# Kernel tuning notes

Hardware: AMD Instinct MI355X
Metric: run time of the kernel (lower is better)

The kernel has to match this reference:

```python
import math
import jax, jax.numpy as jnp
from jax import lax
import numpy as np

D_MODEL = 1024
BATCH = 32
SEQ = 256
DEPTH = 2
DEC_BATCH = 8
DEC_SEQ = 4096
PAST_LEN = 512

GRID_W = 64
N_BRANCH = 4
BRANCH_W = 256
CONV_W = 3
GQA_HEADS = 4
GQA_KV_HEADS = 2
GQA_GROUP = GQA_HEADS // GQA_KV_HEADS
GQA_HEAD_DIM = 64
RET_HEADS = 4
RET_KEY_DIM = 64
RET_VAL_DIM = 64
RET_CHUNK = 128
DIFF_HEADS = 4
DIFF_HEAD_DIM = 32
Q_BLOCK = 128
ROPE_THETA = 10000.0
EPS = 1e-6
GQA_Q_W = GQA_HEADS * GQA_HEAD_DIM
GQA_KV_W = GQA_KV_HEADS * GQA_HEAD_DIM
RET_QK_W = RET_HEADS * RET_KEY_DIM
RET_V_W = RET_HEADS * RET_VAL_DIM
DIFF_QK_W = DIFF_HEADS * 2 * DIFF_HEAD_DIM
DIFF_V_W = DIFF_HEADS * 2 * DIFF_HEAD_DIM
IN_WIDTHS = (
    BRANCH_W, BRANCH_W, BRANCH_W, BRANCH_W,
    GQA_Q_W, GQA_KV_W, GQA_KV_W, BRANCH_W,
    RET_QK_W, RET_QK_W, RET_V_W, BRANCH_W,
    DIFF_QK_W, DIFF_QK_W, DIFF_V_W, BRANCH_W,
)
IN_W = sum(IN_WIDTHS)


def split_points():
    return [int(s) for s in np.cumsum(IN_WIDTHS)[:-1]]


def rms_norm(x, gain=None):
    xf = x.astype(jnp.float32)
    y = xf * lax.rsqrt(jnp.mean(xf * xf, axis=-1, keepdims=True) + EPS)
    if gain is not None:
        y = y * gain.astype(jnp.float32)
    return y.astype(x.dtype)


def axial_rope_tables(n_tokens, head_dim):
    rows = n_tokens // GRID_W
    row = jnp.repeat(jnp.arange(rows, dtype=jnp.float32), GRID_W)
    col = jnp.tile(jnp.arange(GRID_W, dtype=jnp.float32), rows)
    n_axis = head_dim // 4
    inv_freq = ROPE_THETA ** (-jnp.arange(n_axis, dtype=jnp.float32) / n_axis)
    ang = jnp.concatenate([row[:, None] * inv_freq, col[:, None] * inv_freq], axis=-1)
    return jnp.cos(ang), jnp.sin(ang)


def apply_rope(x, cos, sin):
    half = x.shape[-1] // 2
    shape = (1, x.shape[1]) + (1,) * (x.ndim - 3) + (half,)
    cos = cos.reshape(shape).astype(x.dtype)
    sin = sin.reshape(shape).astype(x.dtype)
    x1, x2 = x[..., :half], x[..., half:]
    return jnp.concatenate([x1 * cos - x2 * sin, x1 * sin + x2 * cos], axis=-1)


def map_query_blocks(fn, q):
    B, T = q.shape[:2]
    nb = T // Q_BLOCK
    qb = jnp.moveaxis(q.reshape((B, nb, Q_BLOCK) + q.shape[2:]), 1, 0)
    out = lax.map(fn, qb)
    return jnp.moveaxis(out, 0, 1).reshape((B, T) + out.shape[3:])


def gqa_attention(q, k, v):
    scale = GQA_HEAD_DIM ** -0.5

    def block(qb):
        s = jnp.einsum("bqhgd,bshd->bhgqs", qb, k).astype(jnp.float32) * scale
        p = jax.nn.softmax(s, axis=-1).astype(v.dtype)
        return jnp.einsum("bhgqs,bshd->bqhgd", p, v)

    return map_query_blocks(block, q)


def diff_attention(q, k, v, lam):
    scale = DIFF_HEAD_DIM ** -0.5

    def block(qb):
        s = jnp.einsum("bqhcd,bshcd->bhcqs", qb, k).astype(jnp.float32) * scale
        p = jax.nn.softmax(s, axis=-1)
        a = (p[:, :, 0] - lam * p[:, :, 1]).astype(v.dtype)
        return jnp.einsum("bhqs,bshe->bqhe", a, v)

    return map_query_blocks(block, q)


def short_conv_mixer(b_gate, c_gate, u, conv_w):
    g = c_gate * u
    gp = jnp.pad(g, ((0, 0), (1, 1), (0, 0)))
    y = gp[:, :-2] * conv_w[0] + gp[:, 1:-1] * conv_w[1] + gp[:, 2:] * conv_w[2]
    return b_gate * y


def retention_chunkwise(q, k, v, log_gamma, s0):
    B, T, H, _ = q.shape
    dv = v.shape[-1]
    n_chunks = T // RET_CHUNK
    pos = jnp.arange(RET_CHUNK, dtype=jnp.float32)
    lg = log_gamma.astype(jnp.float32)
    rel = pos[:, None] - pos[None, :]
    decay_mask = jnp.where(rel >= 0, jnp.exp(lg[:, None, None] * jnp.maximum(rel, 0.0)), 0.0)
    q_decay = jnp.exp(lg[None, :] * (pos[:, None] + 1.0))
    k_decay = jnp.exp(lg[None, :] * (RET_CHUNK - 1.0 - pos[:, None]))
    chunk_decay = jnp.exp(lg * RET_CHUNK)

    def to_chunks(a):
        a = a.astype(jnp.float32)
        return jnp.moveaxis(a.reshape(B, n_chunks, RET_CHUNK, H, a.shape[-1]), 1, 0)

    def step(S, blk):
        qc, kc, vc = blk
        scores = jnp.einsum("bihd,bjhd->bhij", qc, kc) * decay_mask
        o = jnp.einsum("bhij,bjhe->bihe", scores, vc)
        o = o + jnp.einsum("bihd,bhde->bihe", qc, S) * q_decay[None, :, :, None]
        S = S * chunk_decay[None, :, None, None] + jnp.einsum(
            "bjhd,bjhe->bhde", kc * k_decay[None, :, :, None], vc)
        return S, o

    s_final, o = lax.scan(step, s0.astype(jnp.float32), (to_chunks(q), to_chunks(k), to_chunks(v)))
    o = jnp.moveaxis(o, 0, 1).reshape(B, T, H, dv)
    return o, s_final


def mixer_sublayer(h, p, lambda_init, rope_gqa, rope_diff, cached):
    latent = cached is not None
    B, T, _ = h.shape
    z = h @ p["w_in"]
    (a_bg, a_cg, a_in, a_gate, g_q, g_k, g_v, g_gate,
     r_q, r_k, r_v, r_gate, d_q, d_k, d_v, d_gate) = jnp.split(z, split_points(), axis=-1)

    y_a = short_conv_mixer(a_bg, a_cg, a_in, p["conv_w"])

    gq = rms_norm(g_q.reshape(B, T, GQA_KV_HEADS, GQA_GROUP, GQA_HEAD_DIM), p["gqa_q_gain"])
    gk = rms_norm(g_k.reshape(B, T, GQA_KV_HEADS, GQA_HEAD_DIM), p["gqa_k_gain"])
    gv = g_v.reshape(B, T, GQA_KV_HEADS, GQA_HEAD_DIM)
    if latent:
        gq = apply_rope(gq, *rope_gqa)
        gk_all = jnp.concatenate([cached[0].astype(gk.dtype), apply_rope(gk, *rope_gqa)], axis=1)
        gv_all = jnp.concatenate([cached[1].astype(gv.dtype), gv], axis=1)
    else:
        gk_all, gv_all = gk, gv
    y_b = gqa_attention(gq, gk_all, gv_all).reshape(B, T, GQA_Q_W)

    rq = r_q.reshape(B, T, RET_HEADS, RET_KEY_DIM)
    rk = r_k.reshape(B, T, RET_HEADS, RET_KEY_DIM) * (RET_KEY_DIM ** -0.5)
    rv = r_v.reshape(B, T, RET_HEADS, RET_VAL_DIM)
    log_g = jax.nn.log_sigmoid(p["ret_decay"].astype(jnp.float32))
    if latent:
        s_fwd, s_bwd = cached[4][:, 0], cached[4][:, 1]
    else:
        s_fwd = s_bwd = jnp.zeros((B, RET_HEADS, RET_KEY_DIM, RET_VAL_DIM), jnp.float32)
    o_f, sf_new = retention_chunkwise(rq, rk, rv, log_g[0], s_fwd)
    o_b, sb_new = retention_chunkwise(jnp.flip(rq, 1), jnp.flip(rk, 1), jnp.flip(rv, 1), log_g[1], s_bwd)
    o_r = (o_f + jnp.flip(o_b, 1)).astype(h.dtype)
    y_c = rms_norm(o_r).reshape(B, T, RET_V_W)

    dq = d_q.reshape(B, T, DIFF_HEADS, 2, DIFF_HEAD_DIM)
    dk = d_k.reshape(B, T, DIFF_HEADS, 2, DIFF_HEAD_DIM)
    dv = d_v.reshape(B, T, DIFF_HEADS, 2 * DIFF_HEAD_DIM)
    lam_p = p["diff_lambda"].astype(jnp.float32)
    lam = jnp.exp(jnp.sum(lam_p[0] * lam_p[1])) - jnp.exp(jnp.sum(lam_p[2] * lam_p[3])) + lambda_init
    if latent:
        dq = apply_rope(dq, *rope_diff)
        dk_all = jnp.concatenate([cached[2].astype(dk.dtype), apply_rope(dk, *rope_diff)], axis=1)
        dv_all = jnp.concatenate([cached[3].astype(dv.dtype), dv], axis=1)
    else:
        dk_all, dv_all = dk, dv
    o_d = diff_attention(dq, dk_all, dv_all, lam)
    y_d = (rms_norm(o_d, p["diff_norm_gain"]) * (1.0 - lambda_init)).reshape(B, T, DIFF_V_W)

    branches = (y_a * jax.nn.silu(a_gate), y_b * jax.nn.silu(g_gate),
                y_c * jax.nn.silu(r_gate), y_d * jax.nn.silu(d_gate))
    gates = jax.nn.sigmoid(h @ p["w_mgate"])
    merged = None
    for i, y in enumerate(branches):
        term = gates[..., i * D_MODEL:(i + 1) * D_MODEL] * (y @ p["w_branch"][i])
        merged = term if merged is None else merged + term
    out = merged @ p["w_out"]
    if latent:
        return out, None
    ret_state = jnp.stack([sf_new, sb_new], axis=1).astype(h.dtype)
    return out, (gk, gv, dk, dv, ret_state)


def adaln_params(cond, w_ada_l, b_ada_l):
    mod = jax.nn.silu(cond) @ w_ada_l + b_ada_l
    return jnp.split(mod, 3, axis=-1)


def setup_inputs(seed: int = 0) -> dict:
    key = jax.random.key(seed)
    ks = jax.random.split(key, 24)
    f32 = jnp.float32

    def nrm(k, shape, s):
        return s * jax.random.normal(k, shape, f32)

    ret_logit = jnp.log(2.0 ** (5.0 + jnp.arange(RET_HEADS, dtype=f32)) - 1.0)
    return {
        "x_prompt": nrm(ks[0], (BATCH, SEQ, D_MODEL), 1.0),
        "x_sample": nrm(ks[1], (DEC_BATCH, DEC_SEQ, D_MODEL), 1.0),
        "cache_gqa_k": nrm(ks[2], (DEC_BATCH, DEPTH, PAST_LEN, GQA_KV_HEADS, GQA_HEAD_DIM), 1.0),
        "cache_gqa_v": nrm(ks[3], (DEC_BATCH, DEPTH, PAST_LEN, GQA_KV_HEADS, GQA_HEAD_DIM), 1.0),
        "cache_diff_k": nrm(ks[4], (DEC_BATCH, DEPTH, PAST_LEN, DIFF_HEADS, 2, DIFF_HEAD_DIM), 1.0),
        "cache_diff_v": nrm(ks[5], (DEC_BATCH, DEPTH, PAST_LEN, DIFF_HEADS, 2 * DIFF_HEAD_DIM), 1.0),
        "state_ret": nrm(ks[6], (DEC_BATCH, DEPTH, 2, RET_HEADS, RET_KEY_DIM, RET_VAL_DIM), 0.5),
        "c": nrm(ks[7], (DEC_BATCH, D_MODEL), 1.0),
        "c_ctx": nrm(ks[8], (D_MODEL,), 1.0),
        "w_ada": nrm(ks[9], (DEPTH, D_MODEL, 3 * D_MODEL), 0.3 * D_MODEL ** -0.5),
        "b_ada": nrm(ks[10], (DEPTH, 3 * D_MODEL), 0.01),
        "norm_gain": 1.0 + nrm(ks[11], (DEPTH, D_MODEL), 0.05),
        "w_in": nrm(ks[12], (DEPTH, D_MODEL, IN_W), D_MODEL ** -0.5),
        "conv_w": nrm(ks[13], (DEPTH, CONV_W, BRANCH_W), CONV_W ** -0.5),
        "gqa_q_gain": 1.0 + nrm(ks[14], (DEPTH, GQA_HEAD_DIM), 0.05),
        "gqa_k_gain": 1.0 + nrm(ks[15], (DEPTH, GQA_HEAD_DIM), 0.05),
        "ret_decay": ret_logit + nrm(ks[16], (DEPTH, 2, RET_HEADS), 0.1),
        "diff_lambda": nrm(ks[17], (DEPTH, 4, DIFF_HEAD_DIM), 0.1),
        "diff_norm_gain": 1.0 + nrm(ks[18], (DEPTH, 2 * DIFF_HEAD_DIM), 0.05),
        "w_branch": nrm(ks[19], (DEPTH, N_BRANCH, BRANCH_W, D_MODEL), BRANCH_W ** -0.5),
        "w_mgate": nrm(ks[20], (DEPTH, D_MODEL, N_BRANCH * D_MODEL), D_MODEL ** -0.5),
        "w_out": nrm(ks[21], (DEPTH, D_MODEL, D_MODEL), D_MODEL ** -0.5),
        "final_gain": 1.0 + nrm(ks[22], (D_MODEL,), 0.05),
    }


def reference(x_prompt, x_sample, cache_gqa_k, cache_gqa_v, cache_diff_k, cache_diff_v, state_ret,
              c, c_ctx, w_ada, b_ada, norm_gain, w_in, conv_w, gqa_q_gain, gqa_k_gain, ret_decay,
              diff_lambda, diff_norm_gain, w_branch, w_mgate, w_out, final_gain):
    n_lat = x_sample.shape[1]
    rope_gqa = axial_rope_tables(n_lat, GQA_HEAD_DIM)
    rope_diff = axial_rope_tables(n_lat, DIFF_HEAD_DIM)
    xp, xs = x_prompt, x_sample
    ctx_lists = ([], [], [], [], [])
    for l in range(DEPTH):
# ... rest of the reference not shown
```

## Files before the change

### kernel.hip

```cpp
#include <hip/hip_runtime.h>
#include <hip/hip_bf16.h>
#include <hip/hip_cooperative_groups.h>
#include <cstdio>
namespace cg = cooperative_groups;

typedef unsigned short u16;
using bf16x8 = __attribute__((ext_vector_type(8))) short;
using f32x16 = __attribute__((ext_vector_type(16))) float;
using u32x4 = __attribute__((ext_vector_type(4))) unsigned;
using u32x2 = __attribute__((ext_vector_type(2))) unsigned;

#define DI __device__ __forceinline__
#define MFMA32(a, b, c) __builtin_amdgcn_mfma_f32_32x32x16_bf16((a), (b), (c), 0, 0, 0)

#ifndef REP_A1
#define REP_A1 1
#endif
#ifndef REP_B2
#define REP_B2 1
#endif
#ifndef PIPE_C
#define PIPE_C true
#endif
constexpr int DM = 1024;
// ... 97 lines not shown
}

__device__ __forceinline__ void xcd_barrier(const XcdBarrier& b) {
    asm volatile("s_waitcnt vmcnt(0)" ::: "memory");
    __syncthreads();
    if (threadIdx.x == 0) {
        unsigned* bar = b.bar;
        __builtin_amdgcn_s_waitcnt(0);
        unsigned nloc = b.st[0], nx = b.st[1];
        if (nloc == 0u) { xcd_barrier_complete(bar, b.x, nloc, nx); b.st[0] = nloc; b.st[1] = nx; }
        const unsigned old = xb_add(&bar[XB_XSUB(b.x)], 1u);
        const unsigned gen = old / nloc;
        if (old + 1u == (gen + 1u) * nloc) {
            __builtin_amdgcn_fence(__ATOMIC_RELEASE, "agent");
            asm volatile("s_waitcnt vmcnt(0)" ::: "memory");
            const unsigned og = xb_add(&bar[XB_TOP], 1u);
            const unsigned tg = og / nx;
            if (og + 1u == (tg + 1u) * nx) xb_add(&bar[XB_TOPGEN], 1u);
            else XB_SPIN(xb_ld(&bar[XB_TOPGEN]) == tg, bar);
            __builtin_amdgcn_fence(__ATOMIC_ACQUIRE, "agent");
            xb_add(&bar[XB_XGEN(b.x)], 1u);
            asm volatile("s_waitcnt vmcnt(0)" ::: "memory");
        } else {
            XB_SPIN(xb_ld(&bar[XB_XGEN(b.x)]) == gen, bar);
            __builtin_amdgcn_fence(__ATOMIC_ACQUIRE, "agent");
            asm volatile("s_waitcnt vmcnt(0)" ::: "memory");
        }
    }
    __syncthreads();
}


DI int kperm(int t) { return (t & ~12) | ((t & 4) << 1) | ((t & 8) >> 1); }
DI float wave_sum(float v) {
  _Pragma("unroll") for (int o = 1; o < 64; o <<= 1) v += __shfl_xor(v, o);
  return v;
}

#define VMWAIT(N) asm volatile("s_waitcnt vmcnt(" #N ")" ::: "memory")
#define RAW_BARRIER() do { asm volatile("s_waitcnt lgkmcnt(0)" ::: "memory"); __builtin_amdgcn_s_barrier(); } while (0)
template <int TB, bool BMAP = false>
DI void gemm_acc(const u16* __restrict__ A, const u16* __restrict__ B, int bstride, int nk, f32x16 (&acc)[2][TB], u16* sm) {
  const int tid = otid(), lane = tid & 63, w = tid >> 6, wn = w >> 1, wt = w & 1, l31 = lane & 31, hf = lane >> 5;
  constexpr int NSTG = (TB == 2) ? 4 : 3;
  constexpr int RB = 64 * TB;
  constexpr int STGB = (128 + RB) * 64;
  constexpr int LPB = RB / 64;
  const int lr = tid >> 2, gsl = (tid & 3) ^ ((lr >> 2) & 3);
  const u16* ga = A + lr * 32 + gsl * 8;
  const u16* gb = B + lr * 32 + gsl * 8;
  char* smb = (char*)sm;
  const int wv = __builtin_amdgcn_readfirstlane(w);
  char* smw = smb + wv * 1024;
  const u16* pa[2];
  const u16* pb[LPB];
  _Pragma("unroll") for (int i = 0; i < 2; ++i) pa[i] = ga + 2048 * i;
  _Pragma("unroll") for (int i = 0; i < LPB; ++i) pb[i] = BMAP ? gb + (size_t)(i & 1) * bstride + 2048 * (i >> 1) : gb + (size_t)(i >> 1) * bstride + 2048 * (i & 1);
#define GEMM_STAGE(ST) do { \
    _Pragma("unroll") for (int i = 0; i < 2; ++i) { \
      __builtin_amdgcn_global_load_lds((const unsigned*)pa[i], (unsigned*)(smw + (ST) * STGB + i * 4096), 16, 0, 0); pa[i] += 4096; } \
    _Pragma("unroll") for (int i = 0; i < LPB; ++i) { \
      __builtin_amdgcn_global_load_lds((const unsigned*)pb[i], (unsigned*)(smw + (ST) * STGB + 8192 + i * 4096), 16, 0, 0); pb[i] += 4096; } \
  } while (0)
  VMWAIT(0);
  _Pragma("unroll") for (int s0 = 0; s0 < NSTG - 1; ++s0) GEMM_STAGE(s0);
  const int sw = (l31 >> 2) & 3;
  const int oa0 = (wn * 64 + l31) * 64 + ((hf ^ sw) << 4), oa1 = (wn * 64 + l31) * 64 + (((2 + hf) ^ sw) << 4);
  const int ob0 = 8192 + (wt * 32 * TB + l31) * 64 + ((hf ^ sw) << 4), ob1 = 8192 + (wt * 32 * TB + l31) * 64 + (((2 + hf) ^ sw) << 4);
  int st = 0, stn = NSTG - 1;
  for (int kt = 0; kt < nk; ++kt) {
    if (kt + NSTG - 2 < nk) { if (TB == 2) VMWAIT(8); else VMWAIT(6); }
    else if (NSTG == 4 && kt + 1 < nk) VMWAIT(4);
    else VMWAIT(0);
    RAW_BARRIER();
    if (kt + NSTG - 1 < nk) GEMM_STAGE(stn);
    __builtin_amdgcn_sched_barrier(0);
    const char* sb = smb + st * STGB;
    if (!BMAP) {
      bf16x8 fa[2][2], fb[2][TB];
      _Pragma("unroll") for (int a = 0; a < 2; ++a) fa[0][a] = *(const bf16x8*)(sb + oa0 + a * 2048);
      _Pragma("unroll") for (int b = 0; b < TB; ++b) fb[0][b] = *(const bf16x8*)(sb + ob0 + b * 2048);
      _Pragma("unroll") for (int a = 0; a < 2; ++a) fa[1][a] = *(const bf16x8*)(sb + oa1 + a * 2048);
      _Pragma("unroll") for (int b = 0; b < TB; ++b) fb[1][b] = *(const bf16x8*)(sb + ob1 + b * 2048);
      __builtin_amdgcn_sched_barrier(0);
      _Pragma("unroll") for (int ks = 0; ks < 2; ++ks) {
        _Pragma("unroll") for (int a = 0; a < 2; ++a)
          _Pragma("unroll") for (int b = 0; b < TB; ++b) acc[a][b] = MFMA32(fa[ks][a], fb[ks][b], acc[a][b]);
        __builtin_amdgcn_sched_barrier(0);
      }
    } else {
      _Pragma("unroll") for (int ks = 0; ks < 2; ++ks) {
        bf16x8 fa[2], fb[TB];
        _Pragma("unroll") for (int a = 0; a < 2; ++a) fa[a] = *(const bf16x8*)(sb + (ks ? oa1 : oa0) + a * 2048);
        _Pragma("unroll") for (int b = 0; b < TB; ++b) fb[b] = *(const bf16x8*)(sb + (ks ? ob1 : ob0) + b * 2048);
        __builtin_amdgcn_sched_barrier(0);
        _Pragma("unroll") for (int a = 0; a < 2; ++a)
          _Pragma("unroll") for (int b = 0; b < TB; ++b) acc[a][b] = MFMA32(fa[a], fb[b], acc[a][b]);
        __builtin_amdgcn_sched_barrier(0);
      }
    }
    st = (st + 1 == NSTG) ? 0 : st + 1;
    stn = (stn + 1 == NSTG) ? 0 : stn + 1;
  }
  RAW_BARRIER();
#undef GEMM_STAGE
}

DI void phase0(CPar& p, unsigned char* smem) {
  const int tid = otid();
  float* tile = (float*)smem;
  for (int job = blockIdx.x; job < 4992; job += gridDim.x) {
    const int l = job / 2496;
    int rem = job - l * 2496;
    const float* src; u16* dst; int C;
    if (rem < 960) { src = p.w_in + (size_t)l * 1024 * 3840; dst = ((u16*)(p.ws + OFF_WinT)) + (size_t)l * 3840 * 1024; C = 3840; }
    else if (rem < 1984) { rem -= 960; src = p.w_mgate + (size_t)l * 1024 * 4096; dst = ((u16*)(p.ws + OFF_WgT)) + (size_t)l * 4096 * 1024; C = 4096; }
    else if (rem < 2240) { rem -= 1984; src = p.w_branch + (size_t)l * 1024 * 1024; dst = ((u16*)(p.ws + OFF_WbT)) + (size_t)l * 1024 * 1024; C = 1024; }
    else { rem -= 2240; src = p.w_out + (size_t)l * 1024 * 1024; dst = ((u16*)(p.ws + OFF_WoT)) + (size_t)l * 1024 * 1024; C = 1024; }
    const int tr = rem & 15, tc = rem >> 4;
    const int r0 = tr * 64, c0 = tc * 64;
    __syncthreads();
    _Pragma("unroll") for (int i = 0; i < 4; ++i) {
      const int rr = (tid >> 4) + 16 * i, cc = (tid & 15) * 4;
      const float4 v = *(const float4*)(src + (size_t)(r0 + rr) * C + c0 + cc);
      tile[rr * 65 + cc + 0] = v.x; tile[rr * 65 + cc + 1] = v.y; tile[rr * 65 + cc + 2] = v.z; tile[rr * 65 + cc + 3] = v.w;
    }
    __syncthreads();
    {
      const int n = tid >> 2, kq = (tid & 3) * 16;
      unsigned wv[8];
      _Pragma("unroll") for (int j = 0; j < 8; ++j) wv[j] = pack2(tile[(kq + 2 * j) * 65 + n], tile[(kq + 2 * j + 1) * 65 + n]);
      u16* d = dst + tix(c0 + n, r0 + kq, 32);
      *(uint4*)d = make_uint4(wv[0], wv[1], wv[2], wv[3]);
      *(uint4*)(d + 8) = make_uint4(wv[4], wv[5], wv[6], wv[7]);
    }
// ... 89 lines not shown
  for (int idx = gt; idx < 8 * 131072; idx += nt) {
    const int b = idx >> 17, rem = idx & 131071;
    ((u16*)(p.ws + OFF_KD))[(size_t)b * NKL * 256 + rem] = f2bf(p.cache_dk[(size_t)(b * 2 + l) * 131072 + rem]);
  }
  for (int idx = gt; idx < 8 * 2 * 64 * 512; idx += nt) {
    const int pk = idx & 511, dv = (idx >> 9) & 63, g = (idx >> 15) & 1, b = idx >> 16;
    ((u16*)(p.ws + OFF_VtG))[((size_t)(b * 2 + g) * 64 + dv) * NKL + kperm(pk)] = f2bf(p.cache_gv[((size_t)(b * 2 + l) * 512 + pk) * 128 + g * 64 + dv]);
  }
  for (int idx = gt; idx < 8 * 4 * 64 * 512; idx += nt) {
    const int pk = idx & 511, dv = (idx >> 9) & 63, h = (idx >> 15) & 3, b = idx >> 17;
    ((u16*)(p.ws + OFF_VtD))[((size_t)(b * 4 + h) * 64 + dv) * NKL + kperm(pk)] = f2bf(p.cache_dv[((size_t)(b * 2 + l) * 512 + pk) * 256 + h * 64 + dv]);
  }
}

#define NLOC(a, r) ((a) * 32 + 8 * ((r) >> 2) + 4 * hf + ((r) & 3))

template <int NB>
DI void a1_epilogue(CPar& p, int l, int nbase, int m0w, f32x16 (&acc)[2][NB], unsigned char* smem) {
  const int lane = otid() & 63, l31 = lane & 31, hf = lane >> 5;
  u16* stg = (u16*)smem + (otid() >> 6) * (32 * 68);
  _Pragma("unroll") for (int b = 0; b < NB; ++b) {
    const int m = m0w + b * 32 + l31;
    const bool ctx = m < MC;
    int bb, t;
    if (ctx) { bb = m >> 8; t = m & 255; } else { const int ml = m - MC; bb = ml >> 12; t = ml & 4095; }
    float v[2][16];
    _Pragma("unroll") for (int a = 0; a < 2; ++a)
      _Pragma("unroll") for (int r = 0; r < 16; ++r) v[a][r] = acc[a][b][r];

    auto rmsn = [&](const float* gain) {
      float ss = 0.f;
      _Pragma("unroll") for (int a = 0; a < 2; ++a)
        _Pragma("unroll") for (int r = 0; r < 16; ++r) ss += v[a][r] * v[a][r];
      ss += __shfl_xor(ss, 32);
      const float rinv = rsqrtf(ss * (1.f / 64.f) + EPSN);
      _Pragma("unroll") for (int a = 0; a < 2; ++a)
        _Pragma("unroll") for (int i = 0; i < 4; ++i) {
          const float4 g = *(const float4*)(gain + a * 32 + 8 * i + 4 * hf);
          v[a][4 * i + 0] *= rinv * g.x; v[a][4 * i + 1] *= rinv * g.y; v[a][4 * i + 2] *= rinv * g.z; v[a][4 * i + 3] *= rinv * g.w;
        }
    };
    auto rope64 = [&]() {
      const int trow = t >> 6, tcol = t & 63;
      const float2* rp = (const float2*)((float*)(p.ws + OFF_rope));
      _Pragma("unroll") for (int r = 0; r < 16; ++r) {
        const int j = 8 * (r >> 2) + 4 * hf + (r & 3);
        const int pos = ((r >> 2) < 2) ? trow : tcol;
        const float2 cs = rp[pos * 16 + (j & 15)];
        const float x1 = v[0][r], x2 = v[1][r];
        v[0][r] = x1 * cs.x - x2 * cs.y;
        v[1][r] = x1 * cs.y + x2 * cs.x;
      }
    };
    auto rope32 = [&]() {
      const int trow = t >> 6, tcol = t & 63;
      const float2* rp = (const float2*)((float*)(p.ws + OFF_rope));
      _Pragma("unroll") for (int a = 0; a < 2; ++a)
        _Pragma("unroll") for (int r = 0; r < 8; ++r) {
          const int j = 8 * (r >> 2) + 4 * hf + (r & 3);
          const int pos = ((r >> 2) == 0) ? trow : tcol;
          const float2 cs = rp[pos * 16 + 2 * (j & 7)];
          const float x1 = v[a][r], x2 = v[a][r + 8];
          v[a][r] = x1 * cs.x - x2 * cs.y;
          v[a][r + 8] = x1 * cs.y + x2 * cs.x;
        }
    };
    auto store_nat = [&](u16* dst) {
// ... 228 lines not shown
  O[0] = zero16(); O[1] = zero16();
  float mref = -1e30f, lsum = 0.f;

  char* smb = (char*)smem;
  constexpr int STGB = 16384;
  const int lr = tid >> 3, gch = (tid & 7) ^ ((lr >> 1) & 7);
  const u16* gk = Kp + (size_t)lr * ldk + gch * 8;
  const u16* gv = Vt + (size_t)lr * ldv + gch * 8;
  const int wv = __builtin_amdgcn_readfirstlane(w);
  char* smw = smb + wv * 1024;
  const u16* pk0 = gk; const u16* pk1 = gk + (size_t)32 * ldk;
  const u16* pv0 = gv; const u16* pv1 = gv + (size_t)32 * ldv;
  const size_t kstep = (size_t)64 * ldk;
#define ATT_STAGE(ST) do { \
    __builtin_amdgcn_global_load_lds((const unsigned*)pk0, (unsigned*)(smw + (ST) * STGB), 16, 0, 0); pk0 += kstep; \
    __builtin_amdgcn_global_load_lds((const unsigned*)pk1, (unsigned*)(smw + (ST) * STGB + 4096), 16, 0, 0); pk1 += kstep; \
    __builtin_amdgcn_global_load_lds((const unsigned*)pv0, (unsigned*)(smw + (ST) * STGB + 8192), 16, 0, 0); pv0 += 64; \
    __builtin_amdgcn_global_load_lds((const unsigned*)pv1, (unsigned*)(smw + (ST) * STGB + 8192 + 4096), 16, 0, 0); pv1 += 64; \
  } while (0)
  const int nt = nkeys >> 6;
  __syncthreads();
  VMWAIT(0);
  ATT_STAGE(0); ATT_STAGE(1); ATT_STAGE(2);
  const int sw = (l31 >> 1) & 7;
  const int kq0 = DIFF ? qi * 4 : 0;
  for (int kt = 0; kt < nt; ++kt) {
    if (kt + 2 < nt) VMWAIT(8); else if (kt + 1 < nt) VMWAIT(4); else VMWAIT(0);
    RAW_BARRIER();
    if (kt + 3 < nt) ATT_STAGE((kt + 3) & 3);
    __builtin_amdgcn_sched_barrier(0);
    const char* sK = smb + (kt & 3) * STGB;
    const char* sV = sK + 8192;
    f32x16 S[2];
    _Pragma("unroll") for (int s = 0; s < NS; ++s)
      _Pragma("unroll") for (int k2 = 0; k2 < 2; ++k2) {
        const bf16x8 kf = *(const bf16x8*)(sK + (k2 * 32 + l31) * 128 + (((kq0 + 2 * s + hf) ^ sw) << 4));
        if (s == 0) { const f32x16 zc = {0.f, 0.f, 0.f, 0.f, 0.f, 0.f, 0.f, 0.f, 0.f, 0.f, 0.f, 0.f, 0.f, 0.f, 0.f, 0.f}; S[k2] = MFMA32(kf, qf[s], zc); }
        else S[k2] = MFMA32(kf, qf[s], S[k2]);
      }
    float mx = S[0][0];
    _Pragma("unroll") for (int k2 = 0; k2 < 2; ++k2)
      _Pragma("unroll") for (int r = 0; r < 16; ++r) mx = fmaxf(mx, S[k2][r]);
    mx = fmaxf(mx, __shfl_xor(mx, 32));
    const float mxs = mx * sc;
    if (__builtin_amdgcn_ballot_w64(mxs > mref + 8.f) != 0ull) {
      const float mnew = (mxs > mref + 8.f) ? mxs : mref;
      const float alpha = __builtin_amdgcn_exp2f(mref - mnew);
      mref = mnew;
      lsum *= alpha;
      _Pragma("unroll") for (int a = 0; a < 2; ++a)
        _Pragma("unroll") for (int r = 0; r < 16; ++r) O[a][r] *= alpha;
    }
    const f32x2 sc2 = {sc, sc}, nm2 = {-mref, -mref};
    f32x2 ps2 = {0.f, 0.f};
    bf16x8 pf[4];
    _Pragma("unroll") for (int k2 = 0; k2 < 2; ++k2)
      _Pragma("unroll") for (int u = 0; u < 2; ++u) {
        u32x4 pk;
        _Pragma("unroll") for (int j = 0; j < 4; ++j) {
          f32x2 v = {S[k2][8 * u + 2 * j], S[k2][8 * u + 2 * j + 1]};
          v = v * sc2 + nm2;
          f32x2 e;
          e.x = __builtin_amdgcn_exp2f(v.x);
          e.y = __builtin_amdgcn_exp2f(v.y);
          ps2 += e;
          pk[j] = pack2(e.x, e.y);
        }
        pf[2 * k2 + u] = __builtin_bit_cast(bf16x8, pk);
      }
    lsum += ps2.x + ps2.y;
    _Pragma("unroll") for (int a = 0; a < 2; ++a)
      _Pragma("unroll") for (int s2 = 0; s2 < 4; ++s2) {
        const bf16x8 vf = *(const bf16x8*)(sV + (a * 32 + l31) * 128 + (((2 * s2 + hf) ^ sw) << 4));
        O[a] = MFMA32(vf, pf[s2], O[a]);
      }
  }
  RAW_BARRIER();
#undef ATT_STAGE
  const float inv = 1.f / (lsum + __shfl_xor(lsum, 32));
  const u16* zg = ((u16*)(p.ws + OFF_Z)) + (size_t)mq * INW;
  if (!DIFF) {
    _Pragma("unroll") for (int a = 0; a < 2; ++a)
      _Pragma("unroll") for (int i = 0; i < 4; ++i) {
        const int col = (unit * 2 + qi) * 64 + a * 32 + 8 * i + 4 * hf;
        const uint2 gv2 = *(const uint2*)(zg + 1536 + col);
        const float y0 = O[a][4 * i + 0] * inv * silu_f(bflo(gv2.x));
        const float y1 = O[a][4 * i + 1] * inv * silu_f(bfhi(gv2.x));
        const float y2 = O[a][4 * i + 2] * inv * silu_f(bflo(gv2.y));
        const float y3 = O[a][4 * i + 3] * inv * silu_f(bfhi(gv2.y));
        *(uint2*)(((u16*)(p.ws + OFF_Y)) + tix(mq, 256 + col, 32)) = make_uint2(pack2(y0, y1), pack2(y2, y3));
      }
  } else {
    float* xb = (float*)smem + qs * 32 * 64;
    if (qi == 1) {
      _Pragma("unroll") for (int a = 0; a < 2; ++a)
        _Pragma("unroll") for (int r = 0; r < 16; ++r) xb[(a * 16 + r) * 64 + lane] = O[a][r] * inv;
    }
    __syncthreads();
    if (qi == 0) {
      const float* lp = p.diff_lambda + l * 128;
      float d1 = 0.f, d2 = 0.f;
      for (int i = 0; i < 32; ++i) { d1 += lp[i] * lp[32 + i]; d2 += lp[64 + i] * lp[96 + i]; }
      const float lam_init = 0.8f - 0.6f * expf(-0.3f * (float)l);
      const float lam = expf(d1) - expf(d2) + lam_init;
      float ss = 0.f;
      _Pragma("unroll") for (int a = 0; a < 2; ++a)
        _Pragma("unroll") for (int r = 0; r < 16; ++r) {
          const float o = O[a][r] * inv - lam * xb[(a * 16 + r) * 64 + lane];
          O[a][r] = o;
          ss += o * o;
        }
      ss += __shfl_xor(ss, 32);
      const float rinv = rsqrtf(ss * (1.f / 64.f) + EPSN) * (1.f - lam_init);
      const float* gn = p.diff_gain + l * 64;
      _Pragma("unroll") for (int a = 0; a < 2; ++a)
        _Pragma("unroll") for (int i = 0; i < 4; ++i) {
          const int nl = a * 32 + 8 * i + 4 * hf;
          const int col = unit * 64 + nl;
          const uint2 gv2 = *(const uint2*)(zg + 3584 + col);
          const float4 g4 = *(const float4*)(gn + nl);
          const float y0 = O[a][4 * i + 0] * rinv * g4.x * silu_f(bflo(gv2.x));
          const float y1 = O[a][4 * i + 1] * rinv * g4.y * silu_f(bfhi(gv2.x));
          const float y2 = O[a][4 * i + 2] * rinv * g4.z * silu_f(bflo(gv2.y));
          const float y3 = O[a][4 * i + 3] * rinv * g4.w * silu_f(bfhi(gv2.y));
          *(uint2*)(((u16*)(p.ws + OFF_Y)) + tix(mq, 768 + col, 32)) = make_uint2(pack2(y0, y1), pack2(y2, y3));
        }
    }
  }
}

DI void r3_item(CPar& p, int l, int item, unsigned char* smem) {
  const int tid = otid(), lane = tid & 63, w = tid >> 6, l31 = lane & 31, hf = lane >> 5;
  bool ctx; int bb, h, c, m0;
  ret_decode(item, ctx, bb, h, c, m0);
  const int iq = w * 32 + l31;
  const int mq = m0 + iq;
  const float LOG2E = 1.4426950408889634f;
  const float lf2 = log_gamma(p, l, 0, h) * LOG2E, lb2 = log_gamma(p, l, 1, h) * LOG2E;
  u16* sK = (u16*)smem;
  u16* sV = sK + 128 * LSTR;
  constexpr int VSTR = 136;
  const u16* Vt = ctx ? ((u16*)(p.ws + OFF_VtRc)) + ((size_t)(bb * 4 + h) * 64) * 256 + c * 128 : ((u16*)(p.ws + OFF_VtRl)) + ((size_t)(bb * 4 + h) * 64) * 4096 + c * 128;
  const int ldv = ctx ? 256 : 4096;
  __syncthreads();
  _Pragma("unroll") for (int i = 0; i < 4; ++i) {
// ... 30 lines not shown
        else wgt = 2.f;
        S[k2][r] *= wgt;
      }
      _Pragma("unroll") for (int u = 0; u < 2; ++u) {
        u32x4 pk;
        pk[0] = pack2(S[k2][8 * u + 0], S[k2][8 * u + 1]);
        pk[1] = pack2(S[k2][8 * u + 2], S[k2][8 * u + 3]);
        pk[2] = pack2(S[k2][8 * u + 4], S[k2][8 * u + 5]);
        pk[3] = pack2(S[k2][8 * u + 6], S[k2][8 * u + 7]);
        pf[2 * k2 + u] = __builtin_bit_cast(bf16x8, pk);
      }
    }
    _Pragma("unroll") for (int a = 0; a < 2; ++a)
      _Pragma("unroll") for (int s2 = 0; s2 < 4; ++s2) {
        const bf16x8 vf = *(const bf16x8*)(sV + (a * 32 + l31) * VSTR + kt * 64 + 16 * s2 + 8 * hf);
        O[a] = MFMA32(vf, pf[s2], O[a]);
      }
  }
  _Pragma("unroll") for (int dir = 0; dir < 2; ++dir) {
    const u16* st = ((u16*)(p.ws + OFF_SinT)) + ((size_t)item * 2 + dir) * 4096;
    const float dq = dir == 0 ? __builtin_amdgcn_exp2f(lf2 * (float)(iq + 1)) : __builtin_amdgcn_exp2f(lb2 * (float)(128 - iq));
    _Pragma("unroll") for (int a = 0; a < 2; ++a) {
      f32x16 X = zero16();
      _Pragma("unroll") for (int s = 0; s < 4; ++s) {
        const bf16x8 sf = *(const bf16x8*)(st + (a * 32 + l31) * 64 + s * 16 + hf * 8);
        X = MFMA32(sf, qf[s], X);
      }
      _Pragma("unroll") for (int r = 0; r < 16; ++r) O[a][r] += X[r] * dq;
    }
  }
  float ss = 0.f;
  _Pragma("unroll") for (int a = 0; a < 2; ++a)
    _Pragma("unroll") for (int r = 0; r < 16; ++r) ss += O[a][r] * O[a][r];
  ss += __shfl_xor(ss, 32);
  const float rinv = rsqrtf(ss * (1.f / 64.f) + EPSN);
  const u16* zg = ((u16*)(p.ws + OFF_Z)) + (size_t)mq * INW + 2560 + h * 64;
  _Pragma("unroll") for (int a = 0; a < 2; ++a)
    _Pragma("unroll") for (int i = 0; i < 4; ++i) {
      const int nl = a * 32 + 8 * i + 4 * hf;
      const uint2 gv2 = *(const uint2*)(zg + nl);
      const float y0 = O[a][4 * i + 0] * rinv * silu_f(bflo(gv2.x));
      const float y1 = O[a][4 * i + 1] * rinv * silu_f(bfhi(gv2.x));
      const float y2 = O[a][4 * i + 2] * rinv * silu_f(bflo(gv2.y));
      const float y3 = O[a][4 * i + 3] * rinv * silu_f(bfhi(gv2.y));
      *(uint2*)(((u16*)(p.ws + OFF_Y)) + tix(mq, 512 + h * 64 + nl, 32)) = make_uint2(pack2(y0, y1), pack2(y2, y3));
    }
}

DI void phaseC(CPar& p, int l, unsigned char* smem) {
  const int lane = otid() & 63, w = otid() >> 6, wn = w >> 1, wt = w & 1, l31 = lane & 31, hf = lane >> 5;
  u16* Mg = ((u16*)(p.ws + OFF_Z));
  for (int tile = vblock(); tile < 8 * 320; tile += gridDim.x) {
    const int grp = tile / 640, rem = tile - grp * 640;
    const int tm = rem >> 1, tn = grp * 2 + (rem & 1);
    unsigned mgp[2][2][8];
    _Pragma("unroll") for (int a = 0; a < 2; ++a)
      _Pragma("unroll") for (int b = 0; b < 2; ++b)
        _Pragma("unroll") for (int r = 0; r < 8; ++r) mgp[a][b][r] = 0u;
    const u16* Ht = ((u16*)(p.ws + OFF_H)) + ((size_t)(tm * 32) << 12);
    _Pragma("unroll 1") for (int pr = 0; pr < 2; ++pr) {
      unsigned gp[2][4][8];
      {
        f32x16 acc[2][4];
        _Pragma("unroll") for (int a = 0; a < 2; ++a)
          _Pragma("unroll") for (int b = 0; b < 4; ++b) acc[a][b] = zero16();
        gemm_acc<4, true>(Ht, ((u16*)(p.ws + OFF_WgT)) + (size_t)l * 4096 * 1024 + ((size_t)((pr * 16 + tn) * 32) << 12), 8 * 32 * 4096, 32, acc, (u16*)smem);
        _Pragma("unroll") for (int a = 0; a < 2; ++a)
          _Pragma("unroll") for (int b = 0; b < 4; ++b)
            _Pragma("unroll") for (int r = 0; r < 8; ++r) gp[a][b][r] = pack2(sigmoid_f(acc[a][b][2 * r]), sigmoid_f(acc[a][b][2 * r + 1]));
      }
      _Pragma("unroll") for (int bh = 0; bh < 2; ++bh) {
        const int br = pr * 2 + bh;
        f32x16 acc[2][2];
        _Pragma("unroll") for (int a = 0; a < 2; ++a)
          _Pragma("unroll") for (int b = 0; b < 2; ++b) acc[a][b] = zero16();
        gemm_acc<2>(((u16*)(p.ws + OFF_Y)) + ((size_t)(tm * 32 + br * 8) << 12), ((u16*)(p.ws + OFF_WbT)) + (size_t)l * 1024 * 1024 + ((size_t)(tn * 32 + br * 8) << 12), 0, 8, acc, (u16*)smem);
        _Pragma("unroll") for (int a = 0; a < 2; ++a)
          _Pragma("unroll") for (int b = 0; b < 2; ++b)
            _Pragma("unroll") for (int r = 0; r < 8; ++r)
              mgp[a][b][r] = pack2(bflo(mgp[a][b][r]) + bflo(gp[a][bh * 2 + b][r]) * acc[a][b][2 * r], bfhi(mgp[a][b][r]) + bfhi(gp[a][bh * 2 + b][r]) * acc[a][b][2 * r + 1]);
      }
    }
    _Pragma("unroll") for (int a = 0; a < 2; ++a)
      _Pragma("unroll") for (int b = 0; b < 2; ++b) {
        const int n = tn * 128 + wt * 64 + b * 32 + l31;
        _Pragma("unroll") for (int r = 0; r < 8; ++r) {
          const int t0 = tm * 128 + wn * 64 + a * 32 + 8 * ((2 * r) >> 2) + 4 * hf + ((2 * r) & 3);
          Mg[tix(t0, n, 32)] = (u16)(mgp[a][b][r] & 0xffffu);
          Mg[tix(t0 + 1, n, 32)] = (u16)(mgp[a][b][r] >> 16);
        }
      }
  }
}

DI void phaseD(CPar& p, int l, unsigned char* smem) {
  const int lane = otid() & 63, w = otid() >> 6, wn = w >> 1, wt = w & 1, l31 = lane & 31, hf = lane >> 5;
  const u16* Mg = ((u16*)(p.ws + OFF_Z));
  for (int tile = vblock(); tile < 8 * 320; tile += gridDim.x) {
    const int tn = tile & 7, tm = tile >> 3;
    f32x16 acc[2][2];
    _Pragma("unroll") for (int a = 0; a < 2; ++a)
      _Pragma("unroll") for (int b = 0; b < 2; ++b) acc[a][b] = zero16();
    gemm_acc<2>(((u16*)(p.ws + OFF_WoT)) + (size_t)l * 1024 * 1024 + ((size_t)(tn * 32) << 12), Mg + ((size_t)(tm * 32) << 12), 0, 32, acc, (u16*)smem);
    _Pragma("unroll") for (int b = 0; b < 2; ++b) {
      const int m = tm * 128 + wt * 64 + b * 32 + l31;
      const int j = m < MC ? 0 : 1 + ((m - MC) >> 12);
      const float* gate = ((float*)(p.ws + OFF_mod)) + (l * 9 + j) * 3072 + 2048 + tn * 128 + wn * 64;
      const float* xr = ((l == 0) ? (m < MC ? p.x_prompt + (size_t)m * 1024 : p.x_sample + (size_t)(m - MC) * 1024) : p.out + (size_t)m * 1024) + tn * 128 + wn * 64;
      float* xo = p.out + (size_t)m * 1024 + tn * 128 + wn * 64;
      _Pragma("unroll") for (int a = 0; a < 2; ++a)
        _Pragma("unroll") for (int i = 0; i < 4; ++i) {
          const int nl = a * 32 + 8 * i + 4 * hf;
          const float4 xv = *(const float4*)(xr + nl);
          const float4 gv = *(const float4*)(gate + nl);
          float4 o;
          o.x = xv.x + gv.x * acc[a][b][4 * i + 0];
          o.y = xv.y + gv.y * acc[a][b][4 * i + 1];
          o.z = xv.z + gv.z * acc[a][b][4 * i + 2];
          o.w = xv.w + gv.w * acc[a][b][4 * i + 3];
          *(float4*)(xo + nl) = o;
        }
    }
  }
}

DI void phaseFinal(CPar& p) {
  const int tid = otid(), lane = tid & 63;
  const int gw = blockIdx.x * 4 + (tid >> 6), nw = gridDim.x * 4;
  for (int row = gw; row < MT; row += nw) {
    float* xr = p.out + (size_t)row * 1024;
    float4 v[4];
    float ss = 0.f;
    _Pragma("unroll") for (int i = 0; i < 4; ++i) {
      v[i] = ((const float4*)xr)[lane + 64 * i];
      ss += v[i].x * v[i].x + v[i].y * v[i].y + v[i].z * v[i].z + v[i].w * v[i].w;
    }
    ss = wave_sum(ss);
    const float rstd = rsqrtf(ss * (1.f / 1024.f) + EPSN);
    _Pragma("unroll") for (int i = 0; i < 4; ++i) {
      const float4 g = *(const float4*)(p.final_gain + 4 * (lane + 64 * i));
      ((float4*)xr)[lane + 64 * i] = make_float4(v[i].x * rstd * g.x, v[i].y * rstd * g.y, v[i].z * rstd * g.z, v[i].w * rstd * g.w);
    }
  }
}

__global__ void __launch_bounds__(256, 2) hybrid_megakernel(Params p_unused) {
  cg::grid_group grid = cg::this_grid();
  __shared__ __attribute__((aligned(16))) unsigned char smem[SMEM_BYTES];
  __shared__ uint4 xb_words;
  if (threadIdx.x == 0) xb_words = make_uint4(0u, 0u, 0u, 0u);
  __syncthreads();
  XcdBarrier xb = xcd_barrier_post(((unsigned*)(PP().ws + OFF_bar)), (volatile LAS unsigned*)&xb_words);
  phase0(PP(), smem);
  grid.sync();
// ... 53 lines not shown
```

Before: 5.022 ms.

## Software-pipeline GEMM k-steps, prefetch attention K/V fragments, retile output projection

The shared GEMM loop now defers the second k-substep's MFMAs to the next iteration, so LDS reads overlap with matrix work. A LEAN template flag keeps the old schedule for the gate GEMMs. The attention inner loop loads all K and V fragments from LDS before issuing its MFMAs. Cross-half reductions now use permlane32_swap instead of shfl_xor. The output projection swaps operands into larger 128x256 tiles (TB=4) with a 128x128 tail and a new transposed residual epilogue. The changes trade register pressure and scalar strided epilogue stores for more MFMA/LDS overlap and more reuse per tile.

```diff
diff --git a/kernel.hip b/kernel.hip
--- a/kernel.hip
+++ b/kernel.hip
@@ -153,6 +153,14 @@
 
 
 DI int kperm(int t) { return (t & ~12) | ((t & 4) << 1) | ((t & 8) >> 1); }
+DI float xhalf_max(float x) {
+  const auto r = __builtin_amdgcn_permlane32_swap(__float_as_uint(x), __float_as_uint(x), false, false);
+  return fmaxf(__uint_as_float(r[0]), __uint_as_float(r[1]));
+}
+DI float xhalf_sum(float x) {
+  const auto r = __builtin_amdgcn_permlane32_swap(__float_as_uint(x), __float_as_uint(x), false, false);
+  return __uint_as_float(r[0]) + __uint_as_float(r[1]);
+}
 DI float wave_sum(float v) {
   _Pragma("unroll") for (int o = 1; o < 64; o <<= 1) v += __shfl_xor(v, o);
   return v;
@@ -160,7 +168,7 @@
 
 #define VMWAIT(N) asm volatile("s_waitcnt vmcnt(" #N ")" ::: "memory")
 #define RAW_BARRIER() do { asm volatile("s_waitcnt lgkmcnt(0)" ::: "memory"); __builtin_amdgcn_s_barrier(); } while (0)
-template <int TB, bool BMAP = false>
+template <int TB, bool BMAP = false, bool LEAN = false>
 DI void gemm_acc(const u16* __restrict__ A, const u16* __restrict__ B, int bstride, int nk, f32x16 (&acc)[2][TB], u16* sm) {
   const int tid = otid(), lane = tid & 63, w = tid >> 6, wn = w >> 1, wt = w & 1, l31 = lane & 31, hf = lane >> 5;
   constexpr int NSTG = (TB == 2) ? 4 : 3;
@@ -189,6 +197,9 @@
   const int oa0 = (wn * 64 + l31) * 64 + ((hf ^ sw) << 4), oa1 = (wn * 64 + l31) * 64 + (((2 + hf) ^ sw) << 4);
   const int ob0 = 8192 + (wt * 32 * TB + l31) * 64 + ((hf ^ sw) << 4), ob1 = 8192 + (wt * 32 * TB + l31) * 64 + (((2 + hf) ^ sw) << 4);
   int st = 0, stn = NSTG - 1;
+  bf16x8 dfa[2], dfb[TB];
+  _Pragma("unroll") for (int a = 0; a < 2; ++a) dfa[a] = bf16x8{0, 0, 0, 0, 0, 0, 0, 0};
+  _Pragma("unroll") for (int b = 0; b < TB; ++b) dfb[b] = bf16x8{0, 0, 0, 0, 0, 0, 0, 0};
   for (int kt = 0; kt < nk; ++kt) {
     if (kt + NSTG - 2 < nk) { if (TB == 2) VMWAIT(8); else VMWAIT(6); }
     else if (NSTG == 4 && kt + 1 < nk) VMWAIT(4);
@@ -197,18 +208,21 @@
     if (kt + NSTG - 1 < nk) GEMM_STAGE(stn);
     __builtin_amdgcn_sched_barrier(0);
     const char* sb = smb + st * STGB;
-    if (!BMAP) {
-      bf16x8 fa[2][2], fb[2][TB];
-      _Pragma("unroll") for (int a = 0; a < 2; ++a) fa[0][a] = *(const bf16x8*)(sb + oa0 + a * 2048);
-      _Pragma("unroll") for (int b = 0; b < TB; ++b) fb[0][b] = *(const bf16x8*)(sb + ob0 + b * 2048);
-      _Pragma("unroll") for (int a = 0; a < 2; ++a) fa[1][a] = *(const bf16x8*)(sb + oa1 + a * 2048);
-      _Pragma("unroll") for (int b = 0; b < TB; ++b) fb[1][b] = *(const bf16x8*)(sb + ob1 + b * 2048);
+    if (!LEAN) {
+      bf16x8 fa0[2], fb0[TB], fa1[2], fb1[TB];
+      _Pragma("unroll") for (int a = 0; a < 2; ++a) fa0[a] = *(const bf16x8*)(sb + oa0 + a * 2048);
+      _Pragma("unroll") for (int b = 0; b < TB; ++b) fb0[b] = *(const bf16x8*)(sb + ob0 + b * 2048);
+      _Pragma("unroll") for (int a = 0; a < 2; ++a) fa1[a] = *(const bf16x8*)(sb + oa1 + a * 2048);
+      _Pragma("unroll") for (int b = 0; b < TB; ++b) fb1[b] = *(const bf16x8*)(sb + ob1 + b * 2048);
       __builtin_amdgcn_sched_barrier(0);
-      _Pragma("unroll") for (int ks = 0; ks < 2; ++ks) {
-        _Pragma("unroll") for (int a = 0; a < 2; ++a)
-          _Pragma("unroll") for (int b = 0; b < TB; ++b) acc[a][b] = MFMA32(fa[ks][a], fb[ks][b], acc[a][b]);
-        __builtin_amdgcn_sched_barrier(0);
-      }
+      _Pragma("unroll") for (int a = 0; a < 2; ++a)
+        _Pragma("unroll") for (int b = 0; b < TB; ++b) acc[a][b] = MFMA32(dfa[a], dfb[b], acc[a][b]);
+      __builtin_amdgcn_sched_barrier(0);
+      _Pragma("unroll") for (int a = 0; a < 2; ++a)
+        _Pragma("unroll") for (int b = 0; b < TB; ++b) acc[a][b] = MFMA32(fa0[a], fb0[b], acc[a][b]);
+      __builtin_amdgcn_sched_barrier(0);
+      _Pragma("unroll") for (int a = 0; a < 2; ++a) dfa[a] = fa1[a];
+      _Pragma("unroll") for (int b = 0; b < TB; ++b) dfb[b] = fb1[b];
     } else {
       _Pragma("unroll") for (int ks = 0; ks < 2; ++ks) {
         bf16x8 fa[2], fb[TB];
@@ -222,6 +236,10 @@
     }
     st = (st + 1 == NSTG) ? 0 : st + 1;
     stn = (stn + 1 == NSTG) ? 0 : stn + 1;
+  }
+  if (!LEAN) {
+    _Pragma("unroll") for (int a = 0; a < 2; ++a)
+      _Pragma("unroll") for (int b = 0; b < TB; ++b) acc[a][b] = MFMA32(dfa[a], dfb[b], acc[a][b]);
   }
   RAW_BARRIER();
 #undef GEMM_STAGE
@@ -377,7 +395,7 @@
       float ss = 0.f;
       _Pragma("unroll") for (int a = 0; a < 2; ++a)
         _Pragma("unroll") for (int r = 0; r < 16; ++r) ss += v[a][r] * v[a][r];
-      ss += __shfl_xor(ss, 32);
+      ss = xhalf_sum(ss);
       const float rinv = rsqrtf(ss * (1.f / 64.f) + EPSN);
       _Pragma("unroll") for (int a = 0; a < 2; ++a)
         _Pragma("unroll") for (int i = 0; i < 4; ++i) {
@@ -672,16 +690,27 @@
     const char* sK = smb + (kt & 3) * STGB;
     const char* sV = sK + 8192;
     f32x16 S[2];
-    _Pragma("unroll") for (int s = 0; s < NS; ++s)
-      _Pragma("unroll") for (int k2 = 0; k2 < 2; ++k2) {
-        const bf16x8 kf = *(const bf16x8*)(sK + (k2 * 32 + l31) * 128 + (((kq0 + 2 * s + hf) ^ sw) << 4));
-        if (s == 0) { const f32x16 zc = {0.f, 0.f, 0.f, 0.f, 0.f, 0.f, 0.f, 0.f, 0.f, 0.f, 0.f, 0.f, 0.f, 0.f, 0.f, 0.f}; S[k2] = MFMA32(kf, qf[s], zc); }
-        else S[k2] = MFMA32(kf, qf[s], S[k2]);
-      }
+    {
+      bf16x8 kf[NS][2];
+      _Pragma("unroll") for (int s = 0; s < NS; ++s)
+        _Pragma("unroll") for (int k2 = 0; k2 < 2; ++k2)
+          kf[s][k2] = *(const bf16x8*)(sK + (k2 * 32 + l31) * 128 + (((kq0 + 2 * s + hf) ^ sw) << 4));
+      __builtin_amdgcn_sched_barrier(0);
+      _Pragma("unroll") for (int s = 0; s < NS; ++s)
+        _Pragma("unroll") for (int k2 = 0; k2 < 2; ++k2) {
+          if (s == 0) { const f32x16 zc = {0.f, 0.f, 0.f, 0.f, 0.f, 0.f, 0.f, 0.f, 0.f, 0.f, 0.f, 0.f, 0.f, 0.f, 0.f, 0.f}; S[k2] = MFMA32(kf[s][k2], qf[s], zc); }
+          else S[k2] = MFMA32(kf[s][k2], qf[s], S[k2]);
+        }
+    }
+    bf16x8 vfr[2][4];
+    _Pragma("unroll") for (int a = 0; a < 2; ++a)
+      _Pragma("unroll") for (int s2 = 0; s2 < 4; ++s2)
+        vfr[a][s2] = *(const bf16x8*)(sV + (a * 32 + l31) * 128 + (((2 * s2 + hf) ^ sw) << 4));
+    __builtin_amdgcn_sched_barrier(0);
     float mx = S[0][0];
     _Pragma("unroll") for (int k2 = 0; k2 < 2; ++k2)
       _Pragma("unroll") for (int r = 0; r < 16; ++r) mx = fmaxf(mx, S[k2][r]);
-    mx = fmaxf(mx, __shfl_xor(mx, 32));
+    mx = xhalf_max(mx);
     const float mxs = mx * sc;
     if (__builtin_amdgcn_ballot_w64(mxs > mref + 8.f) != 0ull) {
       const float mnew = (mxs > mref + 8.f) ? mxs : mref;
@@ -711,13 +740,12 @@
     lsum += ps2.x + ps2.y;
     _Pragma("unroll") for (int a = 0; a < 2; ++a)
       _Pragma("unroll") for (int s2 = 0; s2 < 4; ++s2) {
-        const bf16x8 vf = *(const bf16x8*)(sV + (a * 32 + l31) * 128 + (((2 * s2 + hf) ^ sw) << 4));
-        O[a] = MFMA32(vf, pf[s2], O[a]);
+        O[a] = MFMA32(vfr[a][s2], pf[s2], O[a]);
       }
   }
   RAW_BARRIER();
 #undef ATT_STAGE
-  const float inv = 1.f / (lsum + __shfl_xor(lsum, 32));
+  const float inv = 1.f / xhalf_sum(lsum);
   const u16* zg = ((u16*)(p.ws + OFF_Z)) + (size_t)mq * INW;
   if (!DIFF) {
     _Pragma("unroll") for (int a = 0; a < 2; ++a)
@@ -750,7 +778,7 @@
           O[a][r] = o;
           ss += o * o;
         }
-      ss += __shfl_xor(ss, 32);
+      ss = xhalf_sum(ss);
       const float rinv = rsqrtf(ss * (1.f / 64.f) + EPSN) * (1.f - lam_init);
       const float* gn = p.diff_gain + l * 64;
       _Pragma("unroll") for (int a = 0; a < 2; ++a)
@@ -847,7 +875,7 @@
   float ss = 0.f;
   _Pragma("unroll") for (int a = 0; a < 2; ++a)
     _Pragma("unroll") for (int r = 0; r < 16; ++r) ss += O[a][r] * O[a][r];
-  ss += __shfl_xor(ss, 32);
+  ss = xhalf_sum(ss);
   const float rinv = rsqrtf(ss * (1.f / 64.f) + EPSN);
   const u16* zg = ((u16*)(p.ws + OFF_Z)) + (size_t)mq * INW + 2560 + h * 64;
   _Pragma("unroll") for (int a = 0; a < 2; ++a)
@@ -879,7 +907,7 @@
         f32x16 acc[2][4];
         _Pragma("unroll") for (int a = 0; a < 2; ++a)
           _Pragma("unroll") for (int b = 0; b < 4; ++b) acc[a][b] = zero16();
-        gemm_acc<4, true>(Ht, ((u16*)(p.ws + OFF_WgT)) + (size_t)l * 4096 * 1024 + ((size_t)((pr * 16 + tn) * 32) << 12), 8 * 32 * 4096, 32, acc, (u16*)smem);
+        gemm_acc<4, true, true>(Ht, ((u16*)(p.ws + OFF_WgT)) + (size_t)l * 4096 * 1024 + ((size_t)((pr * 16 + tn) * 32) << 12), 8 * 32 * 4096, 32, acc, (u16*)smem);
         _Pragma("unroll") for (int a = 0; a < 2; ++a)
           _Pragma("unroll") for (int b = 0; b < 4; ++b)
             _Pragma("unroll") for (int r = 0; r < 8; ++r) gp[a][b][r] = pack2(sigmoid_f(acc[a][b][2 * r]), sigmoid_f(acc[a][b][2 * r + 1]));
@@ -889,7 +917,7 @@
         f32x16 acc[2][2];
         _Pragma("unroll") for (int a = 0; a < 2; ++a)
           _Pragma("unroll") for (int b = 0; b < 2; ++b) acc[a][b] = zero16();
-        gemm_acc<2>(((u16*)(p.ws + OFF_Y)) + ((size_t)(tm * 32 + br * 8) << 12), ((u16*)(p.ws + OFF_WbT)) + (size_t)l * 1024 * 1024 + ((size_t)(tn * 32 + br * 8) << 12), 0, 8, acc, (u16*)smem);
+        gemm_acc<2, false, true>(((u16*)(p.ws + OFF_Y)) + ((size_t)(tm * 32 + br * 8) << 12), ((u16*)(p.ws + OFF_WbT)) + (size_t)l * 1024 * 1024 + ((size_t)(tn * 32 + br * 8) << 12), 0, 8, acc, (u16*)smem);
         _Pragma("unroll") for (int a = 0; a < 2; ++a)
           _Pragma("unroll") for (int b = 0; b < 2; ++b)
             _Pragma("unroll") for (int r = 0; r < 8; ++r)
@@ -908,33 +936,48 @@
   }
 }
 
+template <int TB>
+DI void d_epilogue(CPar& p, int l, int tm, int nb0, f32x16 (&acc)[2][TB]) {
+  const int lane = otid() & 63, w = otid() >> 6, wn = w >> 1, wt = w & 1, l31 = lane & 31, hf = lane >> 5;
+  const int m0 = tm * 128 + wn * 64;
+  const int j = m0 < MC ? 0 : 1 + ((m0 - MC) >> 12);
+  const float* gate = ((float*)(p.ws + OFF_mod)) + (l * 9 + j) * 3072 + 2048;
+  const float* xsrc = (l == 0) ? (m0 < MC ? p.x_prompt : p.x_sample - (size_t)MC * 1024) : p.out;
+  _Pragma("unroll") for (int b = 0; b < TB; ++b) {
+    const int n = (TB == 2) ? nb0 + wt * 64 + b * 32 + l31 : nb0 + (b >> 1) * 128 + wt * 64 + (b & 1) * 32 + l31;
+    const float gv = gate[n];
+    const size_t o0 = (size_t)(m0 + 4 * hf) * 1024 + n;
+    const float* xp = xsrc + o0;
+    float* op = p.out + o0;
+    _Pragma("unroll") for (int a = 0; a < 2; ++a)
+      _Pragma("unroll") for (int i = 0; i < 4; ++i) {
+        float xv[4];
+        _Pragma("unroll") for (int q = 0; q < 4; ++q) xv[q] = xp[q * 1024];
+        _Pragma("unroll") for (int q = 0; q < 4; ++q) op[q * 1024] = xv[q] + gv * acc[a][b][4 * i + q];
+        xp += 8 * 1024; op += 8 * 1024;
+        asm volatile("" : "+v"(xp), "+v"(op));
+      }
+  }
+}
+
 DI void phaseD(CPar& p, int l, unsigned char* smem) {
-  const int lane = otid() & 63, w = otid() >> 6, wn = w >> 1, wt = w & 1, l31 = lane & 31, hf = lane >> 5;
   const u16* Mg = ((u16*)(p.ws + OFF_Z));
-  for (int tile = vblock(); tile < 8 * 320; tile += gridDim.x) {
-    const int tn = tile & 7, tm = tile >> 3;
-    f32x16 acc[2][2];
-    _Pragma("unroll") for (int a = 0; a < 2; ++a)
-      _Pragma("unroll") for (int b = 0; b < 2; ++b) acc[a][b] = zero16();
-    gemm_acc<2>(((u16*)(p.ws + OFF_WoT)) + (size_t)l * 1024 * 1024 + ((size_t)(tn * 32) << 12), Mg + ((size_t)(tm * 32) << 12), 0, 32, acc, (u16*)smem);
-    _Pragma("unroll") for (int b = 0; b < 2; ++b) {
-      const int m = tm * 128 + wt * 64 + b * 32 + l31;
-      const int j = m < MC ? 0 : 1 + ((m - MC) >> 12);
-      const float* gate = ((float*)(p.ws + OFF_mod)) + (l * 9 + j) * 3072 + 2048 + tn * 128 + wn * 64;
-      const float* xr = ((l == 0) ? (m < MC ? p.x_prompt + (size_t)m * 1024 : p.x_sample + (size_t)(m - MC) * 1024) : p.out + (size_t)m * 1024) + tn * 128 + wn * 64;
-      float* xo = p.out + (size_t)m * 1024 + tn * 128 + wn * 64;
-      _Pragma("unroll") for (int a = 0; a < 2; ++a)
-        _Pragma("unroll") for (int i = 0; i < 4; ++i) {
-          const int nl = a * 32 + 8 * i + 4 * hf;
-          const float4 xv = *(const float4*)(xr + nl);
-          const float4 gv = *(const float4*)(gate + nl);
-          float4 o;
-          o.x = xv.x + gv.x * acc[a][b][4 * i + 0];
-          o.y = xv.y + gv.y * acc[a][b][4 * i + 1];
-          o.z = xv.z + gv.z * acc[a][b][4 * i + 2];
-          o.w = xv.w + gv.w * acc[a][b][4 * i + 3];
-          *(float4*)(xo + nl) = o;
-        }
+  const u16* Wo = ((u16*)(p.ws + OFF_WoT)) + (size_t)l * 1024 * 1024;
+  for (int tile = vblock(); tile < 1024 + 512; tile += gridDim.x) {
+    if (tile < 1024) {
+      const int np = tile & 3, tm = tile >> 2;
+      f32x16 acc[2][4];
+      _Pragma("unroll") for (int a = 0; a < 2; ++a)
+        _Pragma("unroll") for (int b = 0; b < 4; ++b) acc[a][b] = zero16();
+      gemm_acc<4, true>(Mg + ((size_t)(tm * 32) << 12), Wo + ((size_t)(np * 2 * 32) << 12), 32 * 4096, 32, acc, (u16*)smem);
+      d_epilogue<4>(p, l, tm, np * 256, acc);
+    } else {
+      const int t2 = tile - 1024, big = 1024 + (t2 >> 1), np = big & 3, tm = big >> 2, tn = np * 2 + (t2 & 1);
+      f32x16 acc[2][2];
+      _Pragma("unroll") for (int a = 0; a < 2; ++a)
+        _Pragma("unroll") for (int b = 0; b < 2; ++b) acc[a][b] = zero16();
+      gemm_acc<2>(Mg + ((size_t)(tm * 32) << 12), Wo + ((size_t)(tn * 32) << 12), 0, 32, acc, (u16*)smem);
+      d_epilogue<2>(p, l, tm, tn * 128, acc);
     }
   }
 }
```

Result: faster. 4.874 ms (-2.9%).
